# Optimization experiments

Measured on AMD Instinct MI355X. Metric: run time of the kernel, lower is better.

Reference implementation:

```python
"""One inference step (2 layers) of a hybrid decoder trunk with parallel gated branches.

Each layer (sandwich RMSNorm): h = RMSNorm_pre(x); one combined input projection of h whose
columns are split among three branches (each 512 wide) plus three D_MODEL-wide merge gates:
  A) causal multi-scale pooling mixer (4 channel groups, trailing windows 2/4/8/16, cumulative-sum
     form, mean minus token, per-group linear map, per-channel scale), times SiLU gate path;
  B) Conformer convolution module (pointwise GLU -> causal depthwise conv width 31 -> LayerNorm over
     channels -> swish), times SiLU gate path;
  C) 4-head cross-attention into 256 memory tokens, times SiLU gate path.
Each branch is projected to D_MODEL, merged as sum_n sigmoid(gate_n) * branch_n, then one output
projection; x <- x + RMSNorm_post(out).

Inputs:
  x_prompt (BATCH, SEQ, D_MODEL), x_sample (DEC_BATCH, DEC_SEQ, D_MODEL)
  state_pool (DEPTH, DEC_BATCH, 15, 512)   last 15 pooling-branch input rows
  state_conv (DEPTH, DEC_BATCH, 30, 512)   last 30 GLU-output rows (depthwise conv input)
  cache_mem_k, cache_mem_v (DEPTH, DEC_BATCH, 256, 4, 128)  memory keys / values
  mem_prompt (BATCH, 256, D_MODEL), then weights.
Output tuple:
  (y_prompt (BATCH, SEQ, D_MODEL),
   y_sample (DEC_BATCH, DEC_SEQ, D_MODEL),
   new_pool_prompt (DEPTH, BATCH, 15, 512), new_conv_prompt (DEPTH, BATCH, 30, 512),
   new_mem_k_prompt (DEPTH, BATCH, 256, 4, 128), new_mem_v_prompt (DEPTH, BATCH, 256, 4, 128),
   new_pool_sample (DEPTH, DEC_BATCH, 15, 512), new_conv_sample (DEPTH, DEC_BATCH, 30, 512))
"""
import math
import jax, jax.numpy as jnp
from jax import lax

D_MODEL = 1024
BATCH = 8
SEQ = 2048
DEPTH = 2
DEC_BATCH = 128
DEC_SEQ = 8
PAST_LEN = 16384

BRANCH_W = D_MODEL // 2
N_BRANCH = 3
N_POOL_GROUPS = 4
POOL_WINDOWS = (2, 4, 8, 16)
POOL_GROUP_W = BRANCH_W // N_POOL_GROUPS
POOL_BUF = max(POOL_WINDOWS) - 1
CONV_WIDTH = 31
CONV_BUF = CONV_WIDTH - 1
N_MEM = 256
N_XHEADS = 4
XHEAD_DIM = BRANCH_W // N_XHEADS
N_IN_SLICES = 7
IN_COLS = N_IN_SLICES * BRANCH_W + N_BRANCH * D_MODEL
EPS = 1e-6


def rmsnorm(x, g):
    xf = x.astype(jnp.float32)
    r = xf * lax.rsqrt(jnp.mean(xf * xf, axis=-1, keepdims=True) + EPS)
    return (r * g.astype(jnp.float32)).astype(x.dtype)


def layernorm(x, g, b):
    xf = x.astype(jnp.float32)
    mu = jnp.mean(xf, axis=-1, keepdims=True)
    var = jnp.mean(jnp.square(xf - mu), axis=-1, keepdims=True)
    r = (xf - mu) * lax.rsqrt(var + EPS)
    return (r * g.astype(jnp.float32) + b.astype(jnp.float32)).astype(x.dtype)


def pool_mix(ext, pos0, pool_w, pool_scale):
    """ext: (B, POOL_BUF + S, W) = [previous 15 rows | new rows]; pos0 = absolute position of first new row.
    Trailing-window mean (count = min(pos+1, window)) minus the token, per-group linear, per-channel scale."""
    B, L, W = ext.shape
    S = L - POOL_BUF
    ef = ext.astype(jnp.float32)
    csum = jnp.concatenate([jnp.zeros((B, 1, W), jnp.float32), jnp.cumsum(ef, axis=1)], axis=1)
    pos = (pos0 + jnp.arange(S)).astype(jnp.float32)
    parts = []
    for g, win in enumerate(POOL_WINDOWS):
        cg = csum[..., g * POOL_GROUP_W:(g + 1) * POOL_GROUP_W]
        hi = cg[:, POOL_BUF + 1:POOL_BUF + 1 + S]
        lo = cg[:, POOL_BUF + 1 - win:POOL_BUF + 1 - win + S]
        cnt = jnp.minimum(pos + 1.0, float(win))[None, :, None]
        parts.append((hi - lo) / cnt)
    pooled = jnp.concatenate(parts, axis=-1)
    mixed = (pooled - ef[:, POOL_BUF:]).reshape(B, S, N_POOL_GROUPS, POOL_GROUP_W)
    y = jnp.einsum('bsgc,gcd->bsgd', mixed, pool_w.astype(jnp.float32)).reshape(B, S, W)
    return (y * pool_scale.astype(jnp.float32)).astype(ext.dtype)


def causal_dwconv(ext, conv_w, conv_b):
    """ext: (B, CONV_BUF + S, W); depthwise conv, width 31, valid over ext -> (B, S, W)."""
    W = ext.shape[-1]
    out = lax.conv_general_dilated(ext, conv_w[:, None, :].astype(ext.dtype), window_strides=(1,),
                                   padding='VALID', dimension_numbers=('NWC', 'WIO', 'NWC'),
                                   feature_group_count=W)
    return out + conv_b


def mem_kv(mem, g, w):
    B = mem.shape[0]
    kv = rmsnorm(mem, g) @ w
    k = kv[..., :BRANCH_W].reshape(B, N_MEM, N_XHEADS, XHEAD_DIM)
    v = kv[..., BRANCH_W:].reshape(B, N_MEM, N_XHEADS, XHEAD_DIM)
    return k, v


def layer(x, pool_buf, conv_buf, mk, mv, pos0, g_pre, g_post, w_in, pool_w, pool_scale,
          conv_w, conv_b, conv_ln_g, conv_ln_b, w_branch, w_out):
    B, S, _ = x.shape
    W = BRANCH_W
    h = rmsnorm(x, g_pre)
    proj = h @ w_in
    p_in, p_gate, c_val, c_glu, c_gate, q, x_gate = [proj[..., i * W:(i + 1) * W] for i in range(N_IN_SLICES)]
    merge_logits = proj[..., N_IN_SLICES * W:].reshape(B, S, N_BRANCH, D_MODEL)
    pool_ext = jnp.concatenate([pool_buf, p_in], axis=1)
    a = pool_mix(pool_ext, pos0, pool_w, pool_scale) * jax.nn.silu(p_gate)
    u = c_val * jax.nn.sigmoid(c_glu)
    conv_ext = jnp.concatenate([conv_buf, u], axis=1)
    cv = jax.nn.silu(layernorm(causal_dwconv(conv_ext, conv_w, conv_b), conv_ln_g, conv_ln_b))
    bconv = cv * jax.nn.silu(c_gate)
    qh = q.reshape(B, S, N_XHEADS, XHEAD_DIM)
    s = jnp.einsum('bshd,bmhd->bhsm', qh, mk).astype(jnp.float32) / math.sqrt(XHEAD_DIM)
    p = jax.nn.softmax(s, axis=-1).astype(x.dtype)
    o = jnp.einsum('bhsm,bmhd->bshd', p, mv).reshape(B, S, W)
    cattn = o * jax.nn.silu(x_gate)
    br = jnp.einsum('bsnw,nwd->bsnd', jnp.stack([a, bconv, cattn], axis=2), w_branch)
    merged = jnp.sum(jax.nn.sigmoid(merge_logits) * br, axis=2)
    y = merged @ w_out
    x_new = x + rmsnorm(y, g_post)
    return x_new, pool_ext[:, -POOL_BUF:], conv_ext[:, -CONV_BUF:]


def setup_inputs(seed: int = 0) -> dict:
    key = jax.random.key(seed)
    ks = jax.random.split(key, 24)
    f = jnp.float32
    W = BRANCH_W
    nrm = lambda k, shape, s: jax.random.normal(k, shape, f) * s
    return {
        "x_prompt": nrm(ks[0], (BATCH, SEQ, D_MODEL), 1.0),
        "x_sample": nrm(ks[1], (DEC_BATCH, DEC_SEQ, D_MODEL), 1.0),
        "state_pool": nrm(ks[2], (DEPTH, DEC_BATCH, POOL_BUF, W), 1.0),
        "state_conv": nrm(ks[3], (DEPTH, DEC_BATCH, CONV_BUF, W), 0.5),
        "cache_mem_k": nrm(ks[4], (DEPTH, DEC_BATCH, N_MEM, N_XHEADS, XHEAD_DIM), 1.0),
        "cache_mem_v": nrm(ks[5], (DEPTH, DEC_BATCH, N_MEM, N_XHEADS, XHEAD_DIM), 1.0),
        "mem_prompt": nrm(ks[6], (BATCH, N_MEM, D_MODEL), 1.0),
        "norm_pre": 1.0 + nrm(ks[7], (DEPTH, D_MODEL), 0.05),
        "norm_post": 1.0 + nrm(ks[8], (DEPTH, D_MODEL), 0.05),
        "mem_norm": 1.0 + nrm(ks[9], (DEPTH, D_MODEL), 0.05),
        "w_mem_kv": nrm(ks[10], (DEPTH, D_MODEL, 2 * W), D_MODEL ** -0.5),
        "w_in": nrm(ks[11], (DEPTH, D_MODEL, IN_COLS), D_MODEL ** -0.5),
        "pool_w": nrm(ks[12], (DEPTH, N_POOL_GROUPS, POOL_GROUP_W, POOL_GROUP_W), POOL_GROUP_W ** -0.5),
        "pool_scale": 1.0 + nrm(ks[13], (DEPTH, W), 0.1),
        "conv_w": nrm(ks[14], (DEPTH, CONV_WIDTH, W), CONV_WIDTH ** -0.5),
        "conv_b": nrm(ks[15], (DEPTH, W), 0.02),
        "conv_ln_g": 1.0 + nrm(ks[16], (DEPTH, W), 0.05),
        "conv_ln_b": nrm(ks[17], (DEPTH, W), 0.02),
        "w_branch": nrm(ks[18], (DEPTH, N_BRANCH, W, D_MODEL), W ** -0.5),
        "w_out": nrm(ks[19], (DEPTH, D_MODEL, D_MODEL), D_MODEL ** -0.5),
    }


def reference(x_prompt, x_sample, state_pool, state_conv, cache_mem_k, cache_mem_v, mem_prompt,
              norm_pre, norm_post, mem_norm, w_mem_kv, w_in, pool_w, pool_scale, conv_w, conv_b,
              conv_ln_g, conv_ln_b, w_branch, w_out):
    xp = x_prompt
    xs = x_sample
    pool_p, conv_p, mk_p, mv_p, pool_s, conv_s = [], [], [], [], [], []
    for i in range(DEPTH):
        lw = (norm_pre[i], norm_post[i], w_in[i], pool_w[i], pool_scale[i], conv_w[i], conv_b[i],
              conv_ln_g[i], conv_ln_b[i], w_branch[i], w_out[i])
        mk, mv = mem_kv(mem_prompt, mem_norm[i], w_mem_kv[i])
        zp = jnp.zeros((xp.shape[0], POOL_BUF, BRANCH_W), xp.dtype)
        zc = jnp.zeros((xp.shape[0], CONV_BUF, BRANCH_W), xp.dtype)
        xp, nb_pool, nb_conv = layer(xp, zp, zc, mk, mv, 0, *lw)
        pool_p.append(nb_pool)
        conv_p.append(nb_conv)
        mk_p.append(mk)
        mv_p.append(mv)
        xs, ns_pool, ns_conv = layer(xs, state_pool[i], state_conv[i], cache_mem_k[i], cache_mem_v[i],
                                     PAST_LEN, *lw)
        pool_s.append(ns_pool)
        conv_s.append(ns_conv)
    return (xp, xs, jnp.stack(pool_p), jnp.stack(conv_p), jnp.stack(mk_p), jnp.stack(mv_p),
            jnp.stack(pool_s), jnp.stack(conv_s))
```

## Files before the change

kernel.hip:

```cpp
#include <hip/hip_runtime.h>
#include <hip/hip_cooperative_groups.h>
#include <cstdio>
#include <cstdint>
namespace cg = cooperative_groups;

#define LAS __attribute__((address_space(3)))
typedef unsigned short bf16_t;
typedef short bf16x8 __attribute__((ext_vector_type(8)));
typedef float f32x4 __attribute__((ext_vector_type(4)));
typedef float f32x2 __attribute__((ext_vector_type(2)));
typedef unsigned u32x4 __attribute__((ext_vector_type(4)));
typedef unsigned u32x2 __attribute__((ext_vector_type(2)));

constexpr int D = 1024, NCOL = 6656, MP = 16384, MS = 1024, MT = MP + MS, SEQ = 2048, NSEQ = 128;
constexpr int C_PGATE = 512, C_CVAL = 1024, C_CGLU = 1536, C_CGATE = 2048, C_Q = 2560, C_XGATE = 3072, C_LOGIT = 3584;
constexpr int BR_LD = 1536;
constexpr float EPS = 1e-6f;
constexpr size_t O_POOLP = 17825792, O_CONVP = 17948672, O_MK = 18194432, O_MV = 20291584, O_POOLS = 22388736, O_CONVS = 24354816;
constexpr size_t WS_WIN = 0;
constexpr size_t WS_WKV = WS_WIN + (size_t)2 * NCOL * D * 2;
constexpr size_t WS_WBR = WS_WKV + (size_t)2 * D * D * 2;
constexpr size_t WS_WOUT = WS_WBR + (size_t)6 * D * 512 * 2;
constexpr size_t WS_WPOOL = WS_WOUT + (size_t)2 * D * D * 2;
constexpr size_t WS_H = WS_WPOOL + (size_t)8 * 128 * 128 * 2;
// ... 2 lines not shown
constexpr size_t WS_KVB = WS_PROJ + (size_t)MT * NCOL * 2;
constexpr size_t WS_BR = WS_KVB + (size_t)2 * 2048 * D * 2;
constexpr size_t WS_MRG = WS_BR + (size_t)MT * BR_LD * 2;
constexpr size_t WS_Y = WS_MRG + (size_t)MT * D * 2;
constexpr size_t WS_SSQ = WS_Y + (size_t)MT * D * 2;
constexpr size_t WS_BAR = WS_SSQ + (size_t)MT * 16 * 4;
constexpr size_t WS_END = WS_BAR + 3456 * 4;
constexpr int LDS_BAR_OFF = 140 * 1024 - 16;
constexpr int LDS_BYTES = 140 * 1024;
constexpr int NTHREADS = 512;

#ifndef MK_LAUNCHES
#define MK_LAUNCHES 1
#endif
constexpr int NPHASES = 11;
constexpr int REP1 = 1, REP2 = 1, REP3 = 1, REP4 = 1;

__device__ __forceinline__ unsigned pk2(float lo, float hi) { unsigned r; asm("v_cvt_pk_bf16_f32 %0, %1, %2" : "=v"(r) : "v"(lo), "v"(hi)); return r; }
__device__ __forceinline__ float bflo(unsigned w) { return __uint_as_float(w << 16); }
__device__ __forceinline__ float bfhi(unsigned w) { return __uint_as_float(w & 0xffff0000u); }
__device__ __forceinline__ float bf1(bf16_t b) { return __uint_as_float(((unsigned)b) << 16); }
__device__ __forceinline__ float sigmoidf_(float x) { return __builtin_amdgcn_rcpf(1.0f + __builtin_amdgcn_exp2f(-1.4426950408889634f * x)); }
__device__ __forceinline__ float siluf_(float x) { return x * sigmoidf_(x); }
__device__ __forceinline__ float wave_sum(float v) {
#pragma unroll
    for (int o = 1; o < 64; o <<= 1) v += __shfl_xor(v, o);
    return v;
}
#define LDS_WAIT() asm volatile("s_waitcnt lgkmcnt(0)" ::: "memory")

namespace pg8 {
// ... 21 lines not shown
struct EpiStoreBf16 {
    static constexpr bool PERM = true;
    bf16_t* O; int ldc;
    __device__ __forceinline__ void operator()(const f32x4 (&acc)[2][2][4][2], const Unit& u, int wr, int wc, int fr, int fq) const {
        const int row0 = u.pm * BM + wr * 64 + fr, col0 = u.pn * BM + wc * 32 + 8 * fq;
#pragma unroll
        for (int ai = 0; ai < 2; ++ai)
#pragma unroll
            for (int m = 0; m < 4; ++m) { bf16_t* rowp = O + (size_t)(row0 + ai * HALF + m * 16) * ldc + col0;
#pragma unroll
                for (int bj = 0; bj < 2; ++bj) { const f32x4 v0 = acc[ai][bj][m][0], v1 = acc[ai][bj][m][1];
                    u32x4 w; w.x = pk2(v0[0], v0[1]); w.y = pk2(v0[2], v0[3]); w.z = pk2(v1[0], v1[1]); w.w = pk2(v1[2], v1[3]);
                    *(u32x4*)(rowp + bj * HALF) = w; } }
    }
};
struct EpiKV {
    static constexpr bool PERM = false;
    float* outK; float* outV; bf16_t* kvb;
    __device__ __forceinline__ void operator()(const f32x4 (&acc)[2][2][4][2], const Unit& u, int wr, int wc, int fr, int fq) const {
        const int row0 = u.pm * BM + wr * 64 + fr, col0 = u.pn * BM + wc * 32 + 4 * fq;
        float* of = (u.pn < 2 ? outK : outV) + (size_t)u.z * 2048 * 512; const int cf0 = col0 & 511;
        bf16_t* ob = kvb + (size_t)u.z * 2048 * 1024;
#pragma unroll
        for (int ai = 0; ai < 2; ++ai)
#pragma unroll
            for (int m = 0; m < 4; ++m) { const int r = row0 + ai * HALF + m * 16;
#pragma unroll
                for (int bj = 0; bj < 2; ++bj)
#pragma unroll
                    for (int n = 0; n < 2; ++n) { const f32x4 v = acc[ai][bj][m][n];
                        *(f32x4*)(of + (size_t)r * 512 + cf0 + bj * HALF + n * 16) = v;
                        u32x2 w; w.x = pk2(v[0], v[1]); w.y = pk2(v[2], v[3]);
                        *(u32x2*)(ob + (size_t)r * 1024 + col0 + bj * HALF + n * 16) = w; } }
    }
};
struct EpiMerge {
    static constexpr bool PERM = true;
    const bf16_t* proj; bf16_t* mrg;
    __device__ __forceinline__ void operator()(const f32x4 (&acc)[2][2][4][2], const Unit& u, int wr, int wc, int fr, int fq) const {
        const int row0 = u.pm * BM + wr * 64 + fr, col0 = u.pn * BM + wc * 32 + 8 * fq;
#pragma unroll
        for (int ai = 0; ai < 2; ++ai)
#pragma unroll
            for (int m = 0; m < 4; ++m) { const int r = row0 + ai * HALF + m * 16;
                const bf16_t* lg = proj + (size_t)r * NCOL + C_LOGIT + u.z * D + col0; bf16_t* mp = mrg + (size_t)r * D + col0;
#pragma unroll
                for (int bj = 0; bj < 2; ++bj) { const f32x4 v0 = acc[ai][bj][m][0], v1 = acc[ai][bj][m][1];
                    const u32x4 g = *(const u32x4*)(lg + bj * HALF);
// ... 275 lines not shown
            }
        }
    }
}

template <int T, bool SAMPLE>
__device__ __forceinline__ void pool_task(const Params& p, int layer, LAS unsigned char* lds, int task, int tid, int wave, int lane) {
    constexpr int R = T + 15, NRB = (T + 15) / 16;
    unsigned char* ws = p.ws;
    const bf16_t* proj = (const bf16_t*)(ws + WS_PROJ); bf16_t* br = (bf16_t*)(ws + WS_BR);
    LAS unsigned* PE = (LAS unsigned*)lds;
    LAS unsigned* MX = (LAS unsigned*)(lds + R * 1024);
    int b = 0, t0 = 0, seq = 0, rowbase;
    if (SAMPLE) { seq = task; rowbase = MP + seq * 8; } else { b = task >> 6; t0 = (task & 63) * T; rowbase = b * SEQ + t0; }
    __syncthreads();
    for (int idx = tid; idx < R * 64; idx += NTHREADS) {
        const int row = idx >> 6, c8 = idx & 63; u32x4 w;
        if (SAMPLE) {
            if (row < 15) { const float* src = p.in[I_SPOOL] + (((size_t)layer * NSEQ + seq) * 15 + row) * 512 + 8 * c8; const f32x4 a = *(const f32x4*)src, c = *(const f32x4*)(src + 4);
                w.x = pk2(a.x, a.y); w.y = pk2(a.z, a.w); w.z = pk2(c.x, c.y); w.w = pk2(c.z, c.w);
                if (row >= 8) { float* o = p.out + O_POOLS + (((size_t)layer * NSEQ + seq) * 15 + (row - 8)) * 512 + 8 * c8; *(f32x4*)o = a; *(f32x4*)(o + 4) = c; } }
            else { w = *(const u32x4*)(proj + (size_t)(rowbase + row - 15) * NCOL + 8 * c8);
                float* o = p.out + O_POOLS + (((size_t)layer * NSEQ + seq) * 15 + (row - 8)) * 512 + 8 * c8;
                *(f32x4*)o = (f32x4){bflo(w.x), bfhi(w.x), bflo(w.y), bfhi(w.y)}; *(f32x4*)(o + 4) = (f32x4){bflo(w.z), bfhi(w.z), bflo(w.w), bfhi(w.w)}; }
        } else {
            const int grow = t0 - 15 + row;
            if (grow < 0) w = (u32x4){0u, 0u, 0u, 0u};
            else { w = *(const u32x4*)(proj + (size_t)(b * SEQ + grow) * NCOL + 8 * c8);
                if (grow >= SEQ - 15) { float* o = p.out + O_POOLP + (((size_t)layer * 8 + b) * 15 + (grow - (SEQ - 15))) * 512 + 8 * c8;
                    *(f32x4*)o = (f32x4){bflo(w.x), bfhi(w.x), bflo(w.y), bfhi(w.y)}; *(f32x4*)(o + 4) = (f32x4){bflo(w.z), bfhi(w.z), bflo(w.w), bfhi(w.w)}; } }
        }
        *(LAS u32x4*)(PE + row * 256 + 4 * c8) = w;
    }
    __syncthreads();
    for (int idx = tid; idx < T * 256; idx += NTHREADS) {
        const int t = idx >> 8, cp = idx & 255, g = cp >> 6, win = 2 << g;
        float s0 = 0.f, s1 = 0.f;
        for (int j = 0; j < win; ++j) { const unsigned w = PE[(15 + t - j) * 256 + cp]; s0 += bflo(w); s1 += bfhi(w); }
        const unsigned cur = PE[(15 + t) * 256 + cp];
        float cnt = (float)win; if (!SAMPLE) { const int pp = t0 + t + 1; cnt = (float)(pp < win ? pp : win); }
        const float inv = 1.0f / cnt;
        MX[t * 260 + cp] = pk2(s0 * inv - bflo(cur), s1 * inv - bfhi(cur));
    }
    __syncthreads();
    {
        const int g = wave >> 1, ch = wave & 1, h4 = lane >> 4, c = lane & 15;
        const bf16_t* wt = (const bf16_t*)(ws + WS_WPOOL) + ((size_t)(layer * 4 + g) * 128 + 64 * ch) * 128;
// ... 21 lines not shown
                    u32x2 w; w.x = pk2(a[0] * sc.x * siluf_(bflo(gt.x)), a[1] * sc.y * siluf_(bfhi(gt.x))); w.y = pk2(a[2] * sc.z * siluf_(bflo(gt.y)), a[3] * sc.w * siluf_(bfhi(gt.y)));
                    *(u32x2*)(br + row * BR_LD + col) = w; } } }
    }
}

template <int T, bool SAMPLE>
__device__ __forceinline__ void conv_task(const Params& p, int layer, LAS unsigned char* lds, int task, int tid, int wave, int lane) {
    constexpr int R = T + 30, TT = T / 2;
    unsigned char* ws = p.ws;
    const bf16_t* proj = (const bf16_t*)(ws + WS_PROJ); bf16_t* br = (bf16_t*)(ws + WS_BR);
    LAS unsigned* U = (LAS unsigned*)lds;
    LAS float* CO = (LAS float*)(lds + R * 1024);
    int b = 0, t0 = 0, seq = 0, rowbase;
    if (SAMPLE) { seq = task; rowbase = MP + seq * 8; } else { b = task >> 6; t0 = (task & 63) * T; rowbase = b * SEQ + t0; }
    __syncthreads();
    for (int idx = tid; idx < R * 64; idx += NTHREADS) {
        const int row = idx >> 6, c8 = idx & 63; u32x4 w; float* o = nullptr; bool have = true; f32x4 ua, ub;
        if (SAMPLE && row < 30) {
            const float* src = p.in[I_SCONV] + (((size_t)layer * NSEQ + seq) * 30 + row) * 512 + 8 * c8; ua = *(const f32x4*)src; ub = *(const f32x4*)(src + 4);
            if (row >= 8) o = p.out + O_CONVS + (((size_t)layer * NSEQ + seq) * 30 + (row - 8)) * 512 + 8 * c8;
        } else {
            int grow; if (SAMPLE) grow = rowbase + row - 30; else { const int gs = t0 - 30 + row; have = gs >= 0; grow = b * SEQ + gs; }
            if (have) {
                const u32x4 cv = *(const u32x4*)(proj + (size_t)grow * NCOL + C_CVAL + 8 * c8), cg_ = *(const u32x4*)(proj + (size_t)grow * NCOL + C_CGLU + 8 * c8);
                ua = (f32x4){bflo(cv.x) * sigmoidf_(bflo(cg_.x)), bfhi(cv.x) * sigmoidf_(bfhi(cg_.x)), bflo(cv.y) * sigmoidf_(bflo(cg_.y)), bfhi(cv.y) * sigmoidf_(bfhi(cg_.y))};
                ub = (f32x4){bflo(cv.z) * sigmoidf_(bflo(cg_.z)), bfhi(cv.z) * sigmoidf_(bfhi(cg_.z)), bflo(cv.w) * sigmoidf_(bflo(cg_.w)), bfhi(cv.w) * sigmoidf_(bfhi(cg_.w))};
                if (SAMPLE) o = p.out + O_CONVS + (((size_t)layer * NSEQ + seq) * 30 + (row - 8)) * 512 + 8 * c8;
                else { const int gs = t0 - 30 + row; if (gs >= SEQ - 30) o = p.out + O_CONVP + (((size_t)layer * 8 + b) * 30 + (gs - (SEQ - 30))) * 512 + 8 * c8; }
            } else { ua = (f32x4){0.f, 0.f, 0.f, 0.f}; ub = ua; }
        }
        if (o) { *(f32x4*)o = ua; *(f32x4*)(o + 4) = ub; }
        w.x = pk2(ua.x, ua.y); w.y = pk2(ua.z, ua.w); w.z = pk2(ub.x, ub.y); w.w = pk2(ub.z, ub.w);
        *(LAS u32x4*)(U + row * 256 + 4 * c8) = w;
    }
    __syncthreads();
    {
        const int cp = tid & 255, half = tid >> 8;
        const f32x2* cw = (const f32x2*)(p.in[I_CONVW] + (size_t)layer * 31 * 512) + cp;
        f32x2 wk[31];
#pragma unroll
        for (int k = 0; k < 31; ++k) wk[k] = cw[k * 256];
        const f32x2 bias = *((const f32x2*)(p.in[I_CONVB] + layer * 512) + cp);
        f32x2 acc[TT];
#pragma unroll
        for (int t = 0; t < TT; ++t) acc[t] = bias;
#pragma unroll
        for (int j = 0; j < TT + 30; ++j) {
            const unsigned uu = U[(half * TT + j) * 256 + cp]; const f32x2 uv = (f32x2){bflo(uu), bfhi(uu)};
#pragma unroll
// ... 22 lines not shown
        }
    }
}

constexpr int KS_STRIDE = 272, VT_STRIDE = 528, VT_OFF = 256 * KS_STRIDE;
template <bool SAMPLE>
__device__ __forceinline__ void attn_task(const Params& p, int layer, LAS unsigned char* lds, int task, int tid, int wave, int lane) {
    unsigned char* ws = p.ws;
    const bf16_t* proj = (const bf16_t*)(ws + WS_PROJ); bf16_t* br = (bf16_t*)(ws + WS_BR);
    int b = 0, head, qc = 0, seq = 0;
    if (SAMPLE) { seq = task >> 2; head = task & 3; } else { b = task >> 5; head = (task >> 3) & 3; qc = task & 7; }
    __syncthreads();
    if (SAMPLE) {
        const float* kb = p.in[I_CK] + (((size_t)layer * NSEQ + seq) * 256) * 512 + head * 128; const float* vb = p.in[I_CV] + (((size_t)layer * NSEQ + seq) * 256) * 512 + head * 128;
#pragma unroll
        for (int i = 0; i < 8; ++i) { const int c = tid + NTHREADS * i, key = c >> 4, dc = c & 15; const float* src = kb + (size_t)key * 512 + dc * 8;
            const f32x4 a = *(const f32x4*)src, c2 = *(const f32x4*)(src + 4); u32x4 w; w.x = pk2(a.x, a.y); w.y = pk2(a.z, a.w); w.z = pk2(c2.x, c2.y); w.w = pk2(c2.z, c2.w);
            *(LAS u32x4*)(lds + key * KS_STRIDE + dc * 16) = w; if ((i & 3) == 3) asm volatile("" ::: "memory"); }
#pragma unroll
        for (int i = 0; i < 8; ++i) { const int it = tid + NTHREADS * i, d = it & 127, ch = it >> 7; const float* src = vb + (size_t)(8 * ch) * 512 + d;
            float v[8];
#pragma unroll
            for (int j = 0; j < 8; ++j) v[j] = src[(size_t)j * 512];
            u32x4 w; w.x = pk2(v[0], v[1]); w.y = pk2(v[2], v[3]); w.z = pk2(v[4], v[5]); w.w = pk2(v[6], v[7]);
            *(LAS u32x4*)(lds + VT_OFF + d * VT_STRIDE + ch * 16) = w; if (i & 1) asm volatile("" ::: "memory"); }
    } else {
        const bf16_t* kb = (const bf16_t*)(ws + WS_KVB) + ((size_t)layer * 2048 + b * 256) * 1024 + head * 128; const bf16_t* vb = kb + 512;
#pragma unroll
        for (int i = 0; i < 8; ++i) { const int c = tid + NTHREADS * i, key = c >> 4, dc = c & 15;
            *(LAS u32x4*)(lds + key * KS_STRIDE + dc * 16) = *(const u32x4*)(kb + (size_t)key * 1024 + dc * 8); }
#pragma unroll
        for (int i = 0; i < 8; ++i) { const int it = tid + NTHREADS * i, d = it & 127, ch = it >> 7; const bf16_t* src = vb + (size_t)(8 * ch) * 1024 + d;
            unsigned v[8];
#pragma unroll
            for (int j = 0; j < 8; ++j) v[j] = src[(size_t)j * 1024];
            u32x4 w; w.x = v[0] | (v[1] << 16); w.y = v[2] | (v[3] << 16); w.z = v[4] | (v[5] << 16); w.w = v[6] | (v[7] << 16);
            *(LAS u32x4*)(lds + VT_OFF + d * VT_STRIDE + ch * 16) = w; if (i & 1) asm volatile("" ::: "memory"); }
    }
    __syncthreads();
    const int h4 = lane >> 4, c = lane & 15;
    const int ntiles = SAMPLE ? 1 : 16, nvalid = SAMPLE ? 8 : 16;
    for (int wt = wave; wt < ntiles; wt += 8) {
        const int qrow0 = SAMPLE ? (MP + seq * 8) : (b * SEQ + qc * 256 + wt * 16);
        const int cr = c < nvalid ? c : nvalid - 1;
        const bf16_t* qrow = proj + (size_t)(qrow0 + cr) * NCOL + C_Q + head * 128 + 8 * h4;
        bf16x8 qf[4];
#pragma unroll
        for (int ks = 0; ks < 4; ++ks) qf[ks] = *(const bf16x8*)(qrow + 32 * ks);
        f32x4 s[16];
#pragma unroll
        for (int nb = 0; nb < 16; ++nb) {
            s[nb] = (f32x4){0.f, 0.f, 0.f, 0.f};
// ... 20 lines not shown
        for (int si = 0; si < 8; ++si) { u32x4 w; w.x = pk2(s[2 * si][0], s[2 * si][1]); w.y = pk2(s[2 * si][2], s[2 * si][3]); w.z = pk2(s[2 * si + 1][0], s[2 * si + 1][1]); w.w = pk2(s[2 * si + 1][2], s[2 * si + 1][3]);
            pf[si] = __builtin_bit_cast(bf16x8, w); }
#pragma unroll
        for (int nd = 0; nd < 8; ++nd) {
            f32x4 o = (f32x4){0.f, 0.f, 0.f, 0.f};
#pragma unroll
            for (int si = 0; si < 8; ++si) { const bf16x8 vf = *(const LAS bf16x8*)(lds + VT_OFF + (16 * nd + c) * VT_STRIDE + (32 * si + 8 * h4) * 2);
                o = __builtin_amdgcn_mfma_f32_16x16x32_bf16(vf, pf[si], o, 0, 0, 0); }
            if (c < nvalid) { const size_t row = (size_t)qrow0 + c; const int col = head * 128 + 16 * nd + 4 * h4;
                const u32x2 gt = *(const u32x2*)(proj + row * NCOL + C_XGATE + col);
                u32x2 w; w.x = pk2(o[0] * inv * siluf_(bflo(gt.x)), o[1] * inv * siluf_(bfhi(gt.x))); w.y = pk2(o[2] * inv * siluf_(bflo(gt.y)), o[3] * inv * siluf_(bfhi(gt.y)));
                *(u32x2*)(br + row * BR_LD + 1024 + col) = w; }
            asm volatile("" ::: "memory");
        }
    }
}

__global__ void __launch_bounds__(NTHREADS, 2) mk_fwd(Params p) {
    extern __shared__ __attribute__((aligned(16))) unsigned char lds_raw[];
    LAS unsigned char* lds = (LAS unsigned char*)lds_raw;
    cg::grid_group grid = cg::this_grid();
    const int G = gridDim.x, bx = blockIdx.x;
    const int vcu = (G % 8 == 0) ? (bx % 8) * (G / 8) + bx / 8 : bx;
    const int NGW = G * 8;
#define IDS() int tid = threadIdx.x; asm volatile("" : "+v"(tid)); const int lane = tid & 63, wave = __builtin_amdgcn_readfirstlane(tid >> 6), gw = vcu * 8 + wave; (void)gw; (void)lane
    unsigned char* ws = p.ws;
    const int lo = p.ph_lo, hi = p.ph_hi;
#define IN(k) (lo <= (k) && (k) < hi)
    if (threadIdx.x < 4) ((LAS unsigned*)(lds + LDS_BAR_OFF))[threadIdx.x] = 0u;
    __syncthreads();
    XcdBarrier xbar; xbar.bar = (unsigned*)(ws + WS_BAR); xbar.x = 0; xbar.st = (volatile LAS unsigned*)(lds + LDS_BAR_OFF);
    if (hi - lo > 1) xbar = xcd_barrier_post((unsigned*)(ws + WS_BAR), (volatile LAS unsigned*)(lds + LDS_BAR_OFF));
#define SEAM(k) do { if (IN(k) && IN((k) + 1)) { if (p.use_cg) grid.sync(); else xcd_barrier(xbar); } } while (0)

    if (IN(0)) { IDS(); p0_prologue(p, lds, gw, NGW, wave, lane); }
    SEAM(0);
#pragma unroll 1
    for (int layer = 0; layer < 2; ++layer) {
        const int pb = 1 + 5 * layer;
        if (IN(pb)) for (int rep = 0; rep < REP1; ++rep) {
            { pg8::Gemm g{(const bf16_t*)(ws + WS_H), (const bf16_t*)(ws + WS_WIN) + (size_t)layer * NCOL * D, D, D, D, 0, 0};
              pg8::Order S; S.init(MT, NCOL, 1, 0, G, bx);
              pg8::EpiStoreBf16 E{(bf16_t*)(ws + WS_PROJ), NCOL};
              pg8::gemm_phase<pg8::EpiStoreBf16>(lds, g, S, E); }
            if (layer == 0) {
              pg8::Gemm g{(const bf16_t*)(ws + WS_MEMN), (const bf16_t*)(ws + WS_WKV), D, D, D, 2048u * D * 2u, (unsigned)D * D * 2u};
              pg8::Order S; S.init(2048, D, 2, 0, G, G - 1 - bx);
              pg8::EpiKV E{p.out + O_MK, p.out + O_MV, (bf16_t*)(ws + WS_KVB)};
              pg8::gemm_phase<pg8::EpiKV>(lds, g, S, E); }
        }
        SEAM(pb);
        if (IN(pb + 1)) for (int rep = 0; rep < REP2; ++rep) {
            IDS();
            for (int t = bx; t < 512; t += G) pool_task<32, false>(p, layer, lds, t, tid, wave, lane);
            for (int t = bx; t < 512; t += G) conv_task<32, false>(p, layer, lds, t, tid, wave, lane);
            for (int t = bx; t < 256; t += G) { if (t < 128) pool_task<8, true>(p, layer, lds, t, tid, wave, lane); else conv_task<8, true>(p, layer, lds, t - 128, tid, wave, lane); }
            for (int t = bx; t < 256; t += G) attn_task<false>(p, layer, lds, t, tid, wave, lane);
            for (int t = bx; t < 512; t += G) attn_task<true>(p, layer, lds, t, tid, wave, lane);
        }
        SEAM(pb + 1);
        if (IN(pb + 2)) for (int rep = 0; rep < REP3; ++rep) {
            pg8::Gemm g{(const bf16_t*)(ws + WS_BR), (const bf16_t*)(ws + WS_WBR) + (size_t)layer * 3 * D * 512, 512, BR_LD, 512, 512u * 2u, (unsigned)D * 512u * 2u};
            pg8::Order S; S.init(MT, D, 3, 1, G, bx);
            pg8::EpiMerge E{(const bf16_t*)(ws + WS_PROJ), (bf16_t*)(ws + WS_MRG)};
            pg8::gemm_phase<pg8::EpiMerge>(lds, g, S, E);
        }
        SEAM(pb + 2);
        if (IN(pb + 3)) for (int rep = 0; rep < REP4; ++rep) {
            pg8::Gemm g{(const bf16_t*)(ws + WS_MRG), (const bf16_t*)(ws + WS_WOUT) + (size_t)layer * D * D, D, D, D, 0, 0};
            pg8::Order S; S.init(MT, D, 1, 0, G, bx);
            pg8::EpiY E{(bf16_t*)(ws + WS_Y), (float*)(ws + WS_SSQ)};
            pg8::gemm_phase<pg8::EpiY>(lds, g, S, E);
        }
        SEAM(pb + 3);
        if (IN(pb + 4)) { IDS(); p5_residual(p, layer, gw, NGW, lane); }
        if (layer == 0) SEAM(pb + 4);
    }
#undef IN
#undef SEAM
#undef IDS
}

extern "C" void kernel_launch(void* const* d_in, const int* in_sizes, int n_in, void* d_out, int out_size, void* d_ws, size_t ws_size, hipStream_t stream) {
    static int grid = 0;
    if (grid == 0) {
        if (n_in != 20 || ws_size < WS_END) { fprintf(stderr, "kernel_launch: expected 20 inputs and >= %zu bytes of workspace (got %d, %zu)\n", (size_t)WS_END, n_in, ws_size); grid = -1; return; }
        int dev = 0, cus = 0, per_cu = 0;
        if (hipGetDevice(&dev) != hipSuccess || hipDeviceGetAttribute(&cus, hipDeviceAttributeMultiprocessorCount, dev) != hipSuccess) { grid = -1; return; }
        if (hipFuncSetAttribute((const void*)mk_fwd, hipFuncAttributeMaxDynamicSharedMemorySize, LDS_BYTES) != hipSuccess) { fprintf(stderr, "kernel_launch: hipFuncSetAttribute failed\n"); grid = -1; return; }
        if (hipOccupancyMaxActiveBlocksPerMultiprocessor(&per_cu, (const void*)mk_fwd, NTHREADS, LDS_BYTES) != hipSuccess || per_cu < 1) { fprintf(stderr, "kernel_launch: occupancy query says %d blocks per CU\n", per_cu); (void)hipGetLastError(); per_cu = 1; }
// ... 17 lines not shown
```

Before: 1.454 ms.

## Split mem K/V GEMM with transposed V, batch loads, small-tile decode GEMMs

The combined memory K/V projection is split into a K GEMM and a separate V GEMM computed transposed, so the bf16 V workspace is stored pre-transposed. The prompt attention path can then load V with wide contiguous vector reads instead of strided 2-byte gathers. Pool, conv and sample-attention staging loops now issue all global loads into registers before any LDS writes, to get more loads in flight. The decode-row part of the branch-merge and output GEMMs moves out of the 256-row tiled GEMM into dedicated small MFMA tasks, avoiding padded tile work on 1024 rows. The transposed V epilogue writes fp32 output with scattered scalar stores, which may be costly.

```diff
diff --git a/kernel.hip b/kernel.hip
--- a/kernel.hip
+++ b/kernel.hip
@@ -40,7 +40,7 @@
 #define MK_LAUNCHES 1
 #endif
 constexpr int NPHASES = 11;
-constexpr int REP1 = 1, REP2 = 1, REP3 = 1, REP4 = 1;
+constexpr int REP0 = 1, REP1 = 1, REP2 = 1, REP3 = 1, REP4 = 1, REP5 = 1;
 
 __device__ __forceinline__ unsigned pk2(float lo, float hi) { unsigned r; asm("v_cvt_pk_bf16_f32 %0, %1, %2" : "=v"(r) : "v"(lo), "v"(hi)); return r; }
 __device__ __forceinline__ float bflo(unsigned w) { return __uint_as_float(w << 16); }
@@ -92,13 +92,12 @@
                     *(u32x4*)(rowp + bj * HALF) = w; } }
     }
 };
-struct EpiKV {
+struct EpiK {
     static constexpr bool PERM = false;
-    float* outK; float* outV; bf16_t* kvb;
+    float* outK; bf16_t* kb;
     __device__ __forceinline__ void operator()(const f32x4 (&acc)[2][2][4][2], const Unit& u, int wr, int wc, int fr, int fq) const {
         const int row0 = u.pm * BM + wr * 64 + fr, col0 = u.pn * BM + wc * 32 + 4 * fq;
-        float* of = (u.pn < 2 ? outK : outV) + (size_t)u.z * 2048 * 512; const int cf0 = col0 & 511;
-        bf16_t* ob = kvb + (size_t)u.z * 2048 * 1024;
+        float* of = outK + (size_t)u.z * 2048 * 512; bf16_t* ob = kb + (size_t)u.z * 2048 * 512;
 #pragma unroll
         for (int ai = 0; ai < 2; ++ai)
 #pragma unroll
@@ -106,10 +105,28 @@
 #pragma unroll
                 for (int bj = 0; bj < 2; ++bj)
 #pragma unroll
-                    for (int n = 0; n < 2; ++n) { const f32x4 v = acc[ai][bj][m][n];
-                        *(f32x4*)(of + (size_t)r * 512 + cf0 + bj * HALF + n * 16) = v;
+                    for (int n = 0; n < 2; ++n) { const f32x4 v = acc[ai][bj][m][n]; const int c = col0 + bj * HALF + n * 16;
+                        *(f32x4*)(of + (size_t)r * 512 + c) = v;
                         u32x2 w; w.x = pk2(v[0], v[1]); w.y = pk2(v[2], v[3]);
-                        *(u32x2*)(ob + (size_t)r * 1024 + col0 + bj * HALF + n * 16) = w; } }
+                        *(u32x2*)(ob + (size_t)r * 512 + c) = w; } }
+    }
+};
+struct EpiVt {
+    static constexpr bool PERM = true;
+    float* outV; bf16_t* vt;
+    __device__ __forceinline__ void operator()(const f32x4 (&acc)[2][2][4][2], const Unit& u, int wr, int wc, int fr, int fq) const {
+        const int row0 = u.pm * BM + wr * 64 + fr, col0 = u.pn * BM + wc * 32 + 8 * fq;
+        float* of = outV + (size_t)u.z * 2048 * 512; bf16_t* ob = vt + (size_t)u.z * 512 * 2048;
+#pragma unroll
+        for (int ai = 0; ai < 2; ++ai)
+#pragma unroll
+            for (int m = 0; m < 4; ++m) { const int r = row0 + ai * HALF + m * 16;
+#pragma unroll
+                for (int bj = 0; bj < 2; ++bj) { const f32x4 v0 = acc[ai][bj][m][0], v1 = acc[ai][bj][m][1]; const int c = col0 + bj * HALF;
+                    u32x4 w; w.x = pk2(v0[0], v0[1]); w.y = pk2(v0[2], v0[3]); w.z = pk2(v1[0], v1[1]); w.w = pk2(v1[2], v1[3]);
+                    *(u32x4*)(ob + (size_t)r * 2048 + c) = w;
+#pragma unroll
+                    for (int j = 0; j < 4; ++j) { of[(size_t)(c + j) * 512 + r] = v0[j]; of[(size_t)(c + 4 + j) * 512 + r] = v1[j]; } } }
     }
 };
 struct EpiMerge {
@@ -415,23 +432,32 @@
     int b = 0, t0 = 0, seq = 0, rowbase;
     if (SAMPLE) { seq = task; rowbase = MP + seq * 8; } else { b = task >> 6; t0 = (task & 63) * T; rowbase = b * SEQ + t0; }
     __syncthreads();
-    for (int idx = tid; idx < R * 64; idx += NTHREADS) {
-        const int row = idx >> 6, c8 = idx & 63; u32x4 w;
-        if (SAMPLE) {
-            if (row < 15) { const float* src = p.in[I_SPOOL] + (((size_t)layer * NSEQ + seq) * 15 + row) * 512 + 8 * c8; const f32x4 a = *(const f32x4*)src, c = *(const f32x4*)(src + 4);
-                w.x = pk2(a.x, a.y); w.y = pk2(a.z, a.w); w.z = pk2(c.x, c.y); w.w = pk2(c.z, c.w);
-                if (row >= 8) { float* o = p.out + O_POOLS + (((size_t)layer * NSEQ + seq) * 15 + (row - 8)) * 512 + 8 * c8; *(f32x4*)o = a; *(f32x4*)(o + 4) = c; } }
-            else { w = *(const u32x4*)(proj + (size_t)(rowbase + row - 15) * NCOL + 8 * c8);
-                float* o = p.out + O_POOLS + (((size_t)layer * NSEQ + seq) * 15 + (row - 8)) * 512 + 8 * c8;
-                *(f32x4*)o = (f32x4){bflo(w.x), bfhi(w.x), bflo(w.y), bfhi(w.y)}; *(f32x4*)(o + 4) = (f32x4){bflo(w.z), bfhi(w.z), bflo(w.w), bfhi(w.w)}; }
-        } else {
-            const int grow = t0 - 15 + row;
-            if (grow < 0) w = (u32x4){0u, 0u, 0u, 0u};
-            else { w = *(const u32x4*)(proj + (size_t)(b * SEQ + grow) * NCOL + 8 * c8);
+    if (SAMPLE) {
+        f32x4 sa[2], sb[2]; u32x4 pw;
+#pragma unroll
+        for (int i = 0; i < 2; ++i) { const int idx = tid + NTHREADS * i, row = idx < 960 ? (idx >> 6) : 0, c8 = idx & 63;
+            const float* src = p.in[I_SPOOL] + (((size_t)layer * NSEQ + seq) * 15 + row) * 512 + 8 * c8; sa[i] = *(const f32x4*)src; sb[i] = *(const f32x4*)(src + 4); }
+        { const int row = tid >> 6, c8 = tid & 63; pw = *(const u32x4*)(proj + (size_t)(rowbase + row) * NCOL + 8 * c8); }
+#pragma unroll
+        for (int i = 0; i < 2; ++i) { const int idx = tid + NTHREADS * i, row = idx >> 6, c8 = idx & 63;
+            if (idx < 960) { u32x4 w; w.x = pk2(sa[i].x, sa[i].y); w.y = pk2(sa[i].z, sa[i].w); w.z = pk2(sb[i].x, sb[i].y); w.w = pk2(sb[i].z, sb[i].w);
+                *(LAS u32x4*)(PE + row * 256 + 4 * c8) = w;
+                if (row >= 8) { float* o = p.out + O_POOLS + (((size_t)layer * NSEQ + seq) * 15 + (row - 8)) * 512 + 8 * c8; *(f32x4*)o = sa[i]; *(f32x4*)(o + 4) = sb[i]; } } }
+        { const int row = 15 + (tid >> 6), c8 = tid & 63; *(LAS u32x4*)(PE + row * 256 + 4 * c8) = pw;
+            float* o = p.out + O_POOLS + (((size_t)layer * NSEQ + seq) * 15 + (row - 8)) * 512 + 8 * c8;
+            *(f32x4*)o = (f32x4){bflo(pw.x), bfhi(pw.x), bflo(pw.y), bfhi(pw.y)}; *(f32x4*)(o + 4) = (f32x4){bflo(pw.z), bfhi(pw.z), bflo(pw.w), bfhi(pw.w)}; }
+    } else {
+        constexpr int NCH = R * 64, NIT = (NCH + NTHREADS - 1) / NTHREADS;
+        u32x4 pw[NIT];
+#pragma unroll
+        for (int i = 0; i < NIT; ++i) { const int idx = tid + NTHREADS * i, row = idx >> 6, c8 = idx & 63; int grow = t0 - 15 + row; if (grow < 0 || idx >= NCH) grow = 0;
+            pw[i] = *(const u32x4*)(proj + (size_t)(b * SEQ + grow) * NCOL + 8 * c8); }
+#pragma unroll
+        for (int i = 0; i < NIT; ++i) { const int idx = tid + NTHREADS * i, row = idx >> 6, c8 = idx & 63; const int grow = t0 - 15 + row;
+            if (idx < NCH) { u32x4 w = pw[i]; if (grow < 0) w = (u32x4){0u, 0u, 0u, 0u};
+                *(LAS u32x4*)(PE + row * 256 + 4 * c8) = w;
                 if (grow >= SEQ - 15) { float* o = p.out + O_POOLP + (((size_t)layer * 8 + b) * 15 + (grow - (SEQ - 15))) * 512 + 8 * c8;
-                    *(f32x4*)o = (f32x4){bflo(w.x), bfhi(w.x), bflo(w.y), bfhi(w.y)}; *(f32x4*)(o + 4) = (f32x4){bflo(w.z), bfhi(w.z), bflo(w.w), bfhi(w.w)}; } }
-        }
-        *(LAS u32x4*)(PE + row * 256 + 4 * c8) = w;
+                    *(f32x4*)o = (f32x4){bflo(w.x), bfhi(w.x), bflo(w.y), bfhi(w.y)}; *(f32x4*)(o + 4) = (f32x4){bflo(w.z), bfhi(w.z), bflo(w.w), bfhi(w.w)}; } } }
     }
     __syncthreads();
     for (int idx = tid; idx < T * 256; idx += NTHREADS) {
@@ -483,25 +509,38 @@
     int b = 0, t0 = 0, seq = 0, rowbase;
     if (SAMPLE) { seq = task; rowbase = MP + seq * 8; } else { b = task >> 6; t0 = (task & 63) * T; rowbase = b * SEQ + t0; }
     __syncthreads();
-    for (int idx = tid; idx < R * 64; idx += NTHREADS) {
-        const int row = idx >> 6, c8 = idx & 63; u32x4 w; float* o = nullptr; bool have = true; f32x4 ua, ub;
-        if (SAMPLE && row < 30) {
-            const float* src = p.in[I_SCONV] + (((size_t)layer * NSEQ + seq) * 30 + row) * 512 + 8 * c8; ua = *(const f32x4*)src; ub = *(const f32x4*)(src + 4);
-            if (row >= 8) o = p.out + O_CONVS + (((size_t)layer * NSEQ + seq) * 30 + (row - 8)) * 512 + 8 * c8;
-        } else {
-            int grow; if (SAMPLE) grow = rowbase + row - 30; else { const int gs = t0 - 30 + row; have = gs >= 0; grow = b * SEQ + gs; }
-            if (have) {
-                const u32x4 cv = *(const u32x4*)(proj + (size_t)grow * NCOL + C_CVAL + 8 * c8), cg_ = *(const u32x4*)(proj + (size_t)grow * NCOL + C_CGLU + 8 * c8);
-                ua = (f32x4){bflo(cv.x) * sigmoidf_(bflo(cg_.x)), bfhi(cv.x) * sigmoidf_(bfhi(cg_.x)), bflo(cv.y) * sigmoidf_(bflo(cg_.y)), bfhi(cv.y) * sigmoidf_(bfhi(cg_.y))};
-                ub = (f32x4){bflo(cv.z) * sigmoidf_(bflo(cg_.z)), bfhi(cv.z) * sigmoidf_(bfhi(cg_.z)), bflo(cv.w) * sigmoidf_(bflo(cg_.w)), bfhi(cv.w) * sigmoidf_(bfhi(cg_.w))};
-                if (SAMPLE) o = p.out + O_CONVS + (((size_t)layer * NSEQ + seq) * 30 + (row - 8)) * 512 + 8 * c8;
-                else { const int gs = t0 - 30 + row; if (gs >= SEQ - 30) o = p.out + O_CONVP + (((size_t)layer * 8 + b) * 30 + (gs - (SEQ - 30))) * 512 + 8 * c8; }
-            } else { ua = (f32x4){0.f, 0.f, 0.f, 0.f}; ub = ua; }
-        }
-        if (o) { *(f32x4*)o = ua; *(f32x4*)(o + 4) = ub; }
-        w.x = pk2(ua.x, ua.y); w.y = pk2(ua.z, ua.w); w.z = pk2(ub.x, ub.y); w.w = pk2(ub.z, ub.w);
-        *(LAS u32x4*)(U + row * 256 + 4 * c8) = w;
-    }
+#define GLU8(cv, cg_, ua, ub) do { \
+        ua = (f32x4){bflo(cv.x) * sigmoidf_(bflo(cg_.x)), bfhi(cv.x) * sigmoidf_(bfhi(cg_.x)), bflo(cv.y) * sigmoidf_(bflo(cg_.y)), bfhi(cv.y) * sigmoidf_(bfhi(cg_.y))}; \
+        ub = (f32x4){bflo(cv.z) * sigmoidf_(bflo(cg_.z)), bfhi(cv.z) * sigmoidf_(bfhi(cg_.z)), bflo(cv.w) * sigmoidf_(bflo(cg_.w)), bfhi(cv.w) * sigmoidf_(bfhi(cg_.w))}; } while (0)
+    if (SAMPLE) {
+        f32x4 sa[4], sb[4]; u32x4 cv, cg_;
+#pragma unroll
+        for (int i = 0; i < 4; ++i) { const int idx = tid + NTHREADS * i, row = idx < 1920 ? (idx >> 6) : 0, c8 = idx & 63;
+            const float* src = p.in[I_SCONV] + (((size_t)layer * NSEQ + seq) * 30 + row) * 512 + 8 * c8; sa[i] = *(const f32x4*)src; sb[i] = *(const f32x4*)(src + 4); }
+        { const int row = tid >> 6, c8 = tid & 63; const bf16_t* src = proj + (size_t)(rowbase + row) * NCOL + 8 * c8; cv = *(const u32x4*)(src + C_CVAL); cg_ = *(const u32x4*)(src + C_CGLU); }
+#pragma unroll
+        for (int i = 0; i < 4; ++i) { const int idx = tid + NTHREADS * i, row = idx >> 6, c8 = idx & 63;
+            if (idx < 1920) { u32x4 w; w.x = pk2(sa[i].x, sa[i].y); w.y = pk2(sa[i].z, sa[i].w); w.z = pk2(sb[i].x, sb[i].y); w.w = pk2(sb[i].z, sb[i].w);
+                *(LAS u32x4*)(U + row * 256 + 4 * c8) = w;
+                if (row >= 8) { float* o = p.out + O_CONVS + (((size_t)layer * NSEQ + seq) * 30 + (row - 8)) * 512 + 8 * c8; *(f32x4*)o = sa[i]; *(f32x4*)(o + 4) = sb[i]; } } }
+        { const int row = 30 + (tid >> 6), c8 = tid & 63; f32x4 ua, ub; GLU8(cv, cg_, ua, ub);
+            u32x4 w; w.x = pk2(ua.x, ua.y); w.y = pk2(ua.z, ua.w); w.z = pk2(ub.x, ub.y); w.w = pk2(ub.z, ub.w);
+            *(LAS u32x4*)(U + row * 256 + 4 * c8) = w;
+            float* o = p.out + O_CONVS + (((size_t)layer * NSEQ + seq) * 30 + (row - 8)) * 512 + 8 * c8; *(f32x4*)o = ua; *(f32x4*)(o + 4) = ub; }
+    } else {
+        constexpr int NCH = R * 64, NIT = (NCH + NTHREADS - 1) / NTHREADS;
+        u32x4 cv[NIT], cg_[NIT];
+#pragma unroll
+        for (int i = 0; i < NIT; ++i) { const int idx = tid + NTHREADS * i, row = idx >> 6, c8 = idx & 63; int gs = t0 - 30 + row; if (gs < 0 || idx >= NCH) gs = 0;
+            const bf16_t* src = proj + (size_t)(b * SEQ + gs) * NCOL + 8 * c8; cv[i] = *(const u32x4*)(src + C_CVAL); cg_[i] = *(const u32x4*)(src + C_CGLU); }
+#pragma unroll
+        for (int i = 0; i < NIT; ++i) { const int idx = tid + NTHREADS * i, row = idx >> 6, c8 = idx & 63; const int gs = t0 - 30 + row;
+            if (idx < NCH) { f32x4 ua, ub; GLU8(cv[i], cg_[i], ua, ub); if (gs < 0) { ua = (f32x4){0.f, 0.f, 0.f, 0.f}; ub = ua; }
+                u32x4 w; w.x = pk2(ua.x, ua.y); w.y = pk2(ua.z, ua.w); w.z = pk2(ub.x, ub.y); w.w = pk2(ub.z, ub.w);
+                *(LAS u32x4*)(U + row * 256 + 4 * c8) = w;
+                if (gs >= SEQ - 30) { float* o = p.out + O_CONVP + (((size_t)layer * 8 + b) * 30 + (gs - (SEQ - 30))) * 512 + 8 * c8; *(f32x4*)o = ua; *(f32x4*)(o + 4) = ub; } } }
+    }
+#undef GLU8
     __syncthreads();
     {
         const int cp = tid & 255, half = tid >> 8;
@@ -554,28 +593,33 @@
     if (SAMPLE) {
         const float* kb = p.in[I_CK] + (((size_t)layer * NSEQ + seq) * 256) * 512 + head * 128; const float* vb = p.in[I_CV] + (((size_t)layer * NSEQ + seq) * 256) * 512 + head * 128;
 #pragma unroll
-        for (int i = 0; i < 8; ++i) { const int c = tid + NTHREADS * i, key = c >> 4, dc = c & 15; const float* src = kb + (size_t)key * 512 + dc * 8;
-            const f32x4 a = *(const f32x4*)src, c2 = *(const f32x4*)(src + 4); u32x4 w; w.x = pk2(a.x, a.y); w.y = pk2(a.z, a.w); w.z = pk2(c2.x, c2.y); w.w = pk2(c2.z, c2.w);
-            *(LAS u32x4*)(lds + key * KS_STRIDE + dc * 16) = w; if ((i & 3) == 3) asm volatile("" ::: "memory"); }
-#pragma unroll
-        for (int i = 0; i < 8; ++i) { const int it = tid + NTHREADS * i, d = it & 127, ch = it >> 7; const float* src = vb + (size_t)(8 * ch) * 512 + d;
-            float v[8];
-#pragma unroll
-            for (int j = 0; j < 8; ++j) v[j] = src[(size_t)j * 512];
-            u32x4 w; w.x = pk2(v[0], v[1]); w.y = pk2(v[2], v[3]); w.z = pk2(v[4], v[5]); w.w = pk2(v[6], v[7]);
-            *(LAS u32x4*)(lds + VT_OFF + d * VT_STRIDE + ch * 16) = w; if (i & 1) asm volatile("" ::: "memory"); }
+        for (int hf = 0; hf < 2; ++hf) { f32x4 ka[4], kc[4];
+#pragma unroll
+            for (int i = 0; i < 4; ++i) { const int c = tid + NTHREADS * (4 * hf + i), key = c >> 4, dc = c & 15; const float* src = kb + (size_t)key * 512 + dc * 8; ka[i] = *(const f32x4*)src; kc[i] = *(const f32x4*)(src + 4); }
+#pragma unroll
+            for (int i = 0; i < 4; ++i) { const int c = tid + NTHREADS * (4 * hf + i), key = c >> 4, dc = c & 15;
+                u32x4 w; w.x = pk2(ka[i].x, ka[i].y); w.y = pk2(ka[i].z, ka[i].w); w.z = pk2(kc[i].x, kc[i].y); w.w = pk2(kc[i].z, kc[i].w);
+                *(LAS u32x4*)(lds + key * KS_STRIDE + dc * 16) = w; }
+            asm volatile("" ::: "memory"); }
+        const int d4 = 8 * (wave & 3) + (lane >> 3);
+#pragma unroll
+        for (int i = 0; i < 2; ++i) { const int ch = (lane & 7) + 8 * (wave >> 2) + 16 * i; const float* src = vb + (size_t)(8 * ch) * 512 + 4 * d4;
+            f32x4 v[8];
+#pragma unroll
+            for (int j = 0; j < 8; ++j) v[j] = *(const f32x4*)(src + (size_t)j * 512);
+#pragma unroll
+            for (int q = 0; q < 4; ++q) { u32x4 w; w.x = pk2(v[0][q], v[1][q]); w.y = pk2(v[2][q], v[3][q]); w.z = pk2(v[4][q], v[5][q]); w.w = pk2(v[6][q], v[7][q]);
+                *(LAS u32x4*)(lds + VT_OFF + (4 * d4 + q) * VT_STRIDE + ch * 16) = w; }
+            asm volatile("" ::: "memory"); }
     } else {
-        const bf16_t* kb = (const bf16_t*)(ws + WS_KVB) + ((size_t)layer * 2048 + b * 256) * 1024 + head * 128; const bf16_t* vb = kb + 512;
-#pragma unroll
-        for (int i = 0; i < 8; ++i) { const int c = tid + NTHREADS * i, key = c >> 4, dc = c & 15;
-            *(LAS u32x4*)(lds + key * KS_STRIDE + dc * 16) = *(const u32x4*)(kb + (size_t)key * 1024 + dc * 8); }
-#pragma unroll
-        for (int i = 0; i < 8; ++i) { const int it = tid + NTHREADS * i, d = it & 127, ch = it >> 7; const bf16_t* src = vb + (size_t)(8 * ch) * 1024 + d;
-            unsigned v[8];
-#pragma unroll
-            for (int j = 0; j < 8; ++j) v[j] = src[(size_t)j * 1024];
-            u32x4 w; w.x = v[0] | (v[1] << 16); w.y = v[2] | (v[3] << 16); w.z = v[4] | (v[5] << 16); w.w = v[6] | (v[7] << 16);
-            *(LAS u32x4*)(lds + VT_OFF + d * VT_STRIDE + ch * 16) = w; if (i & 1) asm volatile("" ::: "memory"); }
+        const bf16_t* kb = (const bf16_t*)(ws + WS_KVB) + ((size_t)layer * 2048 + b * 256) * 512 + head * 128;
+        const bf16_t* vt = (const bf16_t*)(ws + WS_KVB) + (size_t)2 * 2048 * 512 + ((size_t)layer * 512 + head * 128) * 2048 + b * 256;
+        u32x4 kw[8], vw[8];
+#pragma unroll
+        for (int i = 0; i < 8; ++i) { const int c = tid + NTHREADS * i; kw[i] = *(const u32x4*)(kb + (size_t)(c >> 4) * 512 + (c & 15) * 8); vw[i] = *(const u32x4*)(vt + (size_t)(c >> 5) * 2048 + (c & 31) * 8); }
+#pragma unroll
+        for (int i = 0; i < 8; ++i) { const int c = tid + NTHREADS * i;
+            *(LAS u32x4*)(lds + (c >> 4) * KS_STRIDE + (c & 15) * 16) = kw[i]; *(LAS u32x4*)(lds + VT_OFF + (c >> 5) * VT_STRIDE + (c & 31) * 16) = vw[i]; }
     }
     __syncthreads();
     const int h4 = lane >> 4, c = lane & 15;
@@ -626,6 +670,52 @@
             asm volatile("" ::: "memory");
         }
     }
+}
+
+
+template <int KSTEPS>
+__device__ __forceinline__ void small_mma(const bf16_t* A, int lda, const bf16_t* Bt, int ldb, int lane, f32x4 (&acc)[2]) {
+    const int h4 = lane >> 4, r = lane & 15;
+    const bf16_t* ap = A + (size_t)r * lda + 8 * h4; const bf16_t* b0 = Bt + (size_t)r * ldb + 8 * h4; const bf16_t* b1 = b0 + (size_t)16 * ldb;
+#pragma unroll 8
+    for (int ks = 0; ks < KSTEPS; ++ks) { const bf16x8 af = *(const bf16x8*)(ap + 32 * ks), w0 = *(const bf16x8*)(b0 + 32 * ks), w1 = *(const bf16x8*)(b1 + 32 * ks);
+        acc[0] = __builtin_amdgcn_mfma_f32_16x16x32_bf16(w0, af, acc[0], 0, 0, 0); acc[1] = __builtin_amdgcn_mfma_f32_16x16x32_bf16(w1, af, acc[1], 0, 0, 0); }
+}
+__device__ __forceinline__ void p3_small(const Params& p, int layer, int task, int wave, int lane) {
+    unsigned char* ws = p.ws; const bf16_t* proj = (const bf16_t*)(ws + WS_PROJ);
+    const int rt = task >> 4, ct = task & 15, wr = wave >> 1, wc = wave & 1, h4 = lane >> 4, c = lane & 15;
+    const int row = MP + 64 * rt + 16 * wr + c, col0 = 64 * ct + 32 * wc + 4 * h4;
+    f32x4 mg[2] = {(f32x4){0.f, 0.f, 0.f, 0.f}, (f32x4){0.f, 0.f, 0.f, 0.f}};
+#pragma unroll 1
+    for (int z = 0; z < 3; ++z) {
+        f32x4 acc[2] = {(f32x4){0.f, 0.f, 0.f, 0.f}, (f32x4){0.f, 0.f, 0.f, 0.f}};
+        u32x2 lg[2];
+#pragma unroll
+        for (int n = 0; n < 2; ++n) lg[n] = *(const u32x2*)(proj + (size_t)row * NCOL + C_LOGIT + z * D + col0 + 16 * n);
+        small_mma<16>((const bf16_t*)(ws + WS_BR) + (size_t)(MP + 64 * rt + 16 * wr) * BR_LD + z * 512, BR_LD,
+                      (const bf16_t*)(ws + WS_WBR) + ((size_t)(layer * 3 + z) * D + 64 * ct + 32 * wc) * 512, 512, lane, acc);
+#pragma unroll
+        for (int n = 0; n < 2; ++n) { mg[n][0] += acc[n][0] * sigmoidf_(bflo(lg[n].x)); mg[n][1] += acc[n][1] * sigmoidf_(bfhi(lg[n].x)); mg[n][2] += acc[n][2] * sigmoidf_(bflo(lg[n].y)); mg[n][3] += acc[n][3] * sigmoidf_(bfhi(lg[n].y)); }
+    }
+#pragma unroll
+    for (int n = 0; n < 2; ++n) { u32x2 w; w.x = pk2(mg[n][0], mg[n][1]); w.y = pk2(mg[n][2], mg[n][3]); *(u32x2*)((bf16_t*)(ws + WS_MRG) + (size_t)row * D + col0 + 16 * n) = w; }
+}
+__device__ __forceinline__ void p4_small(const Params& p, int layer, LAS unsigned char* lds, int task, int wave, int lane) {
+    unsigned char* ws = p.ws;
+    const int rt = task >> 4, ct = task & 15, wr = wave >> 1, wc = wave & 1, h4 = lane >> 4, c = lane & 15;
+    const int row = MP + 64 * rt + 16 * wr + c, col0 = 64 * ct + 32 * wc + 4 * h4;
+    f32x4 acc[2] = {(f32x4){0.f, 0.f, 0.f, 0.f}, (f32x4){0.f, 0.f, 0.f, 0.f}};
+    small_mma<32>((const bf16_t*)(ws + WS_MRG) + (size_t)(MP + 64 * rt + 16 * wr) * D, D, (const bf16_t*)(ws + WS_WOUT) + ((size_t)layer * D + 64 * ct + 32 * wc) * D, D, lane, acc);
+    float s = 0.f;
+#pragma unroll
+    for (int n = 0; n < 2; ++n) { const f32x4 v = acc[n]; s += (v[0] * v[0] + v[1] * v[1]) + (v[2] * v[2] + v[3] * v[3]);
+        u32x2 w; w.x = pk2(v[0], v[1]); w.y = pk2(v[2], v[3]); *(u32x2*)((bf16_t*)(ws + WS_Y) + (size_t)row * D + col0 + 16 * n) = w; }
+    s += __shfl_xor(s, 16); s += __shfl_xor(s, 32);
+    LAS float* red = (LAS float*)lds;
+    __syncthreads();
+    if (h4 == 0) red[(16 * wr + c) * 2 + wc] = s;
+    __syncthreads();
+    if (threadIdx.x < 64) ((float*)(ws + WS_SSQ))[(size_t)(MP + 64 * rt + threadIdx.x) * 16 + ct] = red[threadIdx.x * 2] + red[threadIdx.x * 2 + 1];
 }
 
 __global__ void __launch_bounds__(NTHREADS, 2) mk_fwd(Params p) {
@@ -645,7 +735,7 @@
     if (hi - lo > 1) xbar = xcd_barrier_post((unsigned*)(ws + WS_BAR), (volatile LAS unsigned*)(lds + LDS_BAR_OFF));
 #define SEAM(k) do { if (IN(k) && IN((k) + 1)) { if (p.use_cg) grid.sync(); else xcd_barrier(xbar); } } while (0)
 
-    if (IN(0)) { IDS(); p0_prologue(p, lds, gw, NGW, wave, lane); }
+    if (IN(0)) for (int rep = 0; rep < REP0; ++rep) { IDS(); p0_prologue(p, lds, gw, NGW, wave, lane); }
     SEAM(0);
 #pragma unroll 1
     for (int layer = 0; layer < 2; ++layer) {
@@ -656,10 +746,16 @@
               pg8::EpiStoreBf16 E{(bf16_t*)(ws + WS_PROJ), NCOL};
               pg8::gemm_phase<pg8::EpiStoreBf16>(lds, g, S, E); }
             if (layer == 0) {
-              pg8::Gemm g{(const bf16_t*)(ws + WS_MEMN), (const bf16_t*)(ws + WS_WKV), D, D, D, 2048u * D * 2u, (unsigned)D * D * 2u};
-              pg8::Order S; S.init(2048, D, 2, 0, G, G - 1 - bx);
-              pg8::EpiKV E{p.out + O_MK, p.out + O_MV, (bf16_t*)(ws + WS_KVB)};
-              pg8::gemm_phase<pg8::EpiKV>(lds, g, S, E); }
+              { pg8::Gemm g{(const bf16_t*)(ws + WS_MEMN), (const bf16_t*)(ws + WS_WKV), D, D, D, 2048u * D * 2u, (unsigned)D * D * 2u};
+                pg8::Order S; S.init(2048, 512, 2, 0, G, G - 1 - bx);
+                pg8::EpiK E{p.out + O_MK, (bf16_t*)(ws + WS_KVB)};
+                pg8::gemm_phase<pg8::EpiK>(lds, g, S, E); }
+              { pg8::Gemm g{(const bf16_t*)(ws + WS_WKV) + (size_t)512 * D, (const bf16_t*)(ws + WS_MEMN), D, D, D, (unsigned)D * D * 2u, 2048u * D * 2u};
+                int cv = G - 33 - bx; if (cv < 0) cv += G;
+                pg8::Order S; S.init(512, 2048, 2, 0, G, cv);
+                pg8::EpiVt E{p.out + O_MV, (bf16_t*)(ws + WS_KVB) + (size_t)2 * 2048 * 512};
+                pg8::gemm_phase<pg8::EpiVt>(lds, g, S, E); }
+            }
         }
         SEAM(pb);
         if (IN(pb + 1)) for (int rep = 0; rep < REP2; ++rep) {
@@ -673,19 +769,21 @@
         SEAM(pb + 1);
         if (IN(pb + 2)) for (int rep = 0; rep < REP3; ++rep) {
             pg8::Gemm g{(const bf16_t*)(ws + WS_BR), (const bf16_t*)(ws + WS_WBR) + (size_t)layer * 3 * D * 512, 512, BR_LD, 512, 512u * 2u, (unsigned)D * 512u * 2u};
-            pg8::Order S; S.init(MT, D, 3, 1, G, bx);
+            pg8::Order S; S.init(MP, D, 3, 1, G, bx);
             pg8::EpiMerge E{(const bf16_t*)(ws + WS_PROJ), (bf16_t*)(ws + WS_MRG)};
             pg8::gemm_phase<pg8::EpiMerge>(lds, g, S, E);
+            { IDS(); for (int t = bx; t < 256; t += G) p3_small(p, layer, t, wave, lane); }
         }
         SEAM(pb + 2);
         if (IN(pb + 3)) for (int rep = 0; rep < REP4; ++rep) {
             pg8::Gemm g{(const bf16_t*)(ws + WS_MRG), (const bf16_t*)(ws + WS_WOUT) + (size_t)layer * D * D, D, D, D, 0, 0};
-            pg8::Order S; S.init(MT, D, 1, 0, G, bx);
+            pg8::Order S; S.init(MP, D, 1, 0, G, bx);
             pg8::EpiY E{(bf16_t*)(ws + WS_Y), (float*)(ws + WS_SSQ)};
             pg8::gemm_phase<pg8::EpiY>(lds, g, S, E);
+            { IDS(); for (int t = bx; t < 256; t += G) p4_small(p, layer, lds, t, wave, lane); }
         }
         SEAM(pb + 3);
-        if (IN(pb + 4)) { IDS(); p5_residual(p, layer, gw, NGW, lane); }
+        if (IN(pb + 4)) for (int rep = 0; rep < (layer == 0 ? REP5 : 1); ++rep) { IDS(); p5_residual(p, layer, gw, NGW, lane); }
         if (layer == 0) SEAM(pb + 4);
     }
 #undef IN
```

After: 1.325 ms. 1.1x faster.
